# Optimization experiments

Hardware: AMD Instinct MI355X
Metric: run time of the kernel (lower is better)

## Reference

```python
import math
import jax, jax.numpy as jnp
from jax import lax

D_MODEL = 1024
BATCH = 8
SEQ = 2048
DEPTH = 1
DEC_BATCH = 32
DEC_SEQ = 32
PAST_LEN = 4096

CHUNK = 64
Q_BLOCK = 128
D_INNER = 2 * D_MODEL
SSM_HEAD_DIM = 64
SSM_HEADS = D_INNER // SSM_HEAD_DIM
SSM_GROUPS = 8
HEADS_PER_GROUP = SSM_HEADS // SSM_GROUPS
SSM_STATE = 128
CONV_WIDTH = 4
CONV_DIM = D_INNER + 2 * SSM_GROUPS * SSM_STATE
MLA_HEADS = 16
QK_NOPE = 128
QK_ROPE = 64
V_HEAD = 128
Q_RANK = 512
KV_RANK = 512
ROPE_THETA = 10000.0
ATTN_SCALE = (QK_NOPE + QK_ROPE) ** -0.5
D_FF = 4 * D_MODEL
RMS_EPS = 1e-6
LN_EPS = 1e-5
ALPHA = (2 * DEPTH) ** 0.25
BETA = (8 * DEPTH) ** -0.25
IN_SPLITS = [2 * D_MODEL,
             2 * D_MODEL + D_INNER,
             2 * D_MODEL + D_INNER + CONV_DIM,
             2 * D_MODEL + D_INNER + CONV_DIM + SSM_HEADS,
             2 * D_MODEL + D_INNER + CONV_DIM + SSM_HEADS + Q_RANK]
IN_COLS = 2 * D_MODEL + D_INNER + CONV_DIM + SSM_HEADS + Q_RANK + KV_RANK + QK_ROPE


def _rmsnorm(t):
    tf = t.astype(jnp.float32)
    return (tf * lax.rsqrt(jnp.mean(tf * tf, axis=-1, keepdims=True) + RMS_EPS)).astype(t.dtype)


def _layernorm(t, g, b):
    tf = t.astype(jnp.float32)
    mu = jnp.mean(tf, axis=-1, keepdims=True)
    var = jnp.mean(jnp.square(tf - mu), axis=-1, keepdims=True)
    return ((tf - mu) * lax.rsqrt(var + LN_EPS)).astype(t.dtype) * g + b


def _rope(t, pos):
    inv = ROPE_THETA ** (-jnp.arange(0, QK_ROPE, 2, dtype=jnp.float32) / QK_ROPE)
    ang = pos.astype(jnp.float32)[:, None] * inv[None, :]
    cos = jnp.cos(ang)[None, :, None, :].astype(t.dtype)
    sin = jnp.sin(ang)[None, :, None, :].astype(t.dtype)
    t1, t2 = jnp.split(t, 2, axis=-1)
    return jnp.concatenate([t1 * cos - t2 * sin, t1 * sin + t2 * cos], axis=-1)


def _causal_conv(xbc, conv_state, conv_w, conv_b):
    L = xbc.shape[1]
    xp = jnp.concatenate([conv_state, xbc], axis=1)
    out = conv_b + sum(xp[:, k:k + L] * conv_w[k] for k in range(CONV_WIDTH))
    return jax.nn.silu(out), xp[:, L:]


def _ssd(xh, dt, a, bm, cm, s0, chunk):
    bsz, L = xh.shape[:2]
    nc = L // chunk

    def blocks(t):
        return jnp.moveaxis(t.reshape(bsz, nc, chunk, *t.shape[2:]), 1, 0)

    causal = jnp.tril(jnp.ones((chunk, chunk), dtype=bool))[None, :, :, None, None]

    def step(s, inp):
        xc, dtc, bc, cc = inp
        dtype = xc.dtype
        acum = jnp.cumsum((dtc * a).astype(jnp.float32), axis=1)
        seg = jnp.where(causal, acum[:, :, None] - acum[:, None, :], -jnp.inf)
        xdt = xc * dtc[..., None]
        cb = jnp.einsum('bign,bjgn->bijg', cc, bc)
        y = jnp.einsum('bijg,bijgr,bjgrp->bigrp', cb, jnp.exp(seg).astype(dtype), xdt)
        y = y + jnp.einsum('bign,bgrpn->bigrp', cc, s) * jnp.exp(acum).astype(dtype)[..., None]
        w_end = jnp.exp(acum[:, -1:] - acum).astype(dtype)
        s_new = (s * jnp.exp(acum[:, -1]).astype(dtype)[..., None, None]
                 + jnp.einsum('bjgr,bjgn,bjgrp->bgrpn', w_end, bc, xdt))
        return s_new.astype(s.dtype), y

    s_fin, ys = lax.scan(step, s0, (blocks(xh), blocks(dt), blocks(bm), blocks(cm)))
    return jnp.moveaxis(ys, 0, 1).reshape(xh.shape), s_fin


def _mla_attend(q_nope, q_pe, ckv, kpe, w_uk, w_uv, q_pos, k_pos):
    q_lat = jnp.einsum('bqhd,chd->bqhc', q_nope, w_uk)
    s = (jnp.einsum('bqhc,bkc->bhqk', q_lat, ckv)
         + jnp.einsum('bqhr,bkr->bhqk', q_pe, kpe)).astype(jnp.float32) * ATTN_SCALE
    mask = (k_pos[None, :] // CHUNK) <= (q_pos[:, None] // CHUNK)
    p = jax.nn.softmax(jnp.where(mask[None, None], s, -jnp.inf), axis=-1).astype(ckv.dtype)
    o_lat = jnp.einsum('bhqk,bkc->bqhc', p, ckv)
    return jnp.einsum('bqhc,chv->bqhv', o_lat, w_uv)


def _layer(x, pos0, lp, past):
    bsz, L, _ = x.shape
    dtype = x.dtype
    proj = x @ lp['w_in']
    gate_pre, z, xbc, dt_raw, q_a, kv_a = jnp.split(proj, IN_SPLITS, axis=-1)
    g_ssm, g_mla = jnp.split(jax.nn.sigmoid(gate_pre + lp['b_gate']), 2, axis=-1)
    pos = pos0 + jnp.arange(L, dtype=jnp.int32)

    if past is None:
        conv_state = jnp.zeros((bsz, CONV_WIDTH - 1, CONV_DIM), dtype)
        s0 = jnp.zeros((bsz, SSM_GROUPS, HEADS_PER_GROUP, SSM_HEAD_DIM, SSM_STATE), dtype)
        chunk = CHUNK
    else:
        conv_state = past['conv']
        s0 = past['ssm'].reshape(bsz, SSM_GROUPS, HEADS_PER_GROUP, SSM_HEAD_DIM, SSM_STATE)
        chunk = L
    xbc, conv_new = _causal_conv(xbc, conv_state, lp['conv_w'], lp['conv_b'])
    xs, bm, cm = jnp.split(xbc, [D_INNER, D_INNER + SSM_GROUPS * SSM_STATE], axis=-1)
    xh = xs.reshape(bsz, L, SSM_GROUPS, HEADS_PER_GROUP, SSM_HEAD_DIM)
    bm = bm.reshape(bsz, L, SSM_GROUPS, SSM_STATE)
    cm = cm.reshape(bsz, L, SSM_GROUPS, SSM_STATE)
    dt = jax.nn.softplus(dt_raw + lp['dt_bias']).reshape(bsz, L, SSM_GROUPS, HEADS_PER_GROUP)
    a = -jnp.exp(lp['a_log']).reshape(SSM_GROUPS, HEADS_PER_GROUP)
    yh, s_fin = _ssd(xh, dt, a, bm, cm, s0, chunk)
    yh = yh + xh * lp['d_skip'].reshape(SSM_GROUPS, HEADS_PER_GROUP, 1)
    yg = (yh.reshape(bsz, L, D_INNER) * jax.nn.silu(z)).reshape(bsz, L, SSM_GROUPS, D_INNER // SSM_GROUPS)
    yg = _rmsnorm(yg).reshape(bsz, L, D_INNER) * lp['ssm_norm_g']
    y_ssm = yg @ lp['w_ssm_proj']

    q = ((_rmsnorm(q_a) * lp['q_norm_g']) @ lp['w_q_b']).reshape(bsz, L, MLA_HEADS, QK_NOPE + QK_ROPE)
    q_nope, q_pe = jnp.split(q, [QK_NOPE], axis=-1)
    q_pe = _rope(q_pe, pos)
    ckv, kpe = jnp.split(kv_a, [KV_RANK], axis=-1)
    ckv = _rmsnorm(ckv) * lp['kv_norm_g']
    kpe = _rope(kpe[:, :, None, :], pos)[:, :, 0, :]
    if past is None:
        def block(i):
            q0 = i * Q_BLOCK
            return _mla_attend(lax.dynamic_slice_in_dim(q_nope, q0, Q_BLOCK, axis=1),
                               lax.dynamic_slice_in_dim(q_pe, q0, Q_BLOCK, axis=1),
                               ckv, kpe, lp['w_uk'], lp['w_uv'],
                               q0 + jnp.arange(Q_BLOCK, dtype=jnp.int32), pos)
        o = lax.map(block, jnp.arange(L // Q_BLOCK, dtype=jnp.int32))
        o = jnp.moveaxis(o, 0, 1).reshape(bsz, L, MLA_HEADS * V_HEAD)
    else:
        ckv_all = jnp.concatenate([past['ckv'], ckv], axis=1)
        kpe_all = jnp.concatenate([past['kpe'], kpe], axis=1)
        k_pos = jnp.arange(ckv_all.shape[1], dtype=jnp.int32)
        o = _mla_attend(q_nope, q_pe, ckv_all, kpe_all, lp['w_uk'], lp['w_uv'], pos, k_pos)
        o = o.reshape(bsz, L, MLA_HEADS * V_HEAD)
    y_mla = o @ lp['w_mla_proj']

    mix = (g_ssm * y_ssm + g_mla * y_mla) @ lp['w_out']
    h = _layernorm(ALPHA * x + mix, lp['ln1_g'], lp['ln1_b'])
    ff = jnp.square(jax.nn.relu(h @ lp['w_up'])) @ lp['w_down']
    y = _layernorm(ALPHA * h + ff, lp['ln2_g'], lp['ln2_b'])
    s_fin = s_fin.reshape(bsz, SSM_HEADS, SSM_HEAD_DIM, SSM_STATE)
    return y, ckv, kpe, s_fin, conv_new


def setup_inputs(seed: int = 0) -> dict:
    key = jax.random.key(seed)
    ks = jax.random.split(key, 32)
    f32 = jnp.float32
    nrm = lambda k, shape, s: jax.random.normal(k, shape, f32) * s
    dt0 = jnp.exp(jax.random.uniform(ks[8], (DEPTH, SSM_HEADS), f32) * (math.log(0.1) - math.log(0.001)) + math.log(0.001))
    return {
        'x_prompt': nrm(ks[0], (BATCH, SEQ, D_MODEL), 1.0),
        'x_sample': nrm(ks[1], (DEC_BATCH, DEC_SEQ, D_MODEL), 1.0),
        'cache_ckv': nrm(ks[2], (DEPTH, DEC_BATCH, PAST_LEN, KV_RANK), 1.0),
        'cache_kpe': nrm(ks[3], (DEPTH, DEC_BATCH, PAST_LEN, QK_ROPE), 1.0),
        'state_ssm': nrm(ks[4], (DEPTH, DEC_BATCH, SSM_HEADS, SSM_HEAD_DIM, SSM_STATE), 0.5),
        'state_conv': nrm(ks[5], (DEPTH, DEC_BATCH, CONV_WIDTH - 1, CONV_DIM), 1.0),
        'w_in': nrm(ks[6], (DEPTH, D_MODEL, IN_COLS), D_MODEL ** -0.5),
        'b_gate': nrm(ks[7], (DEPTH, 2 * D_MODEL), 0.02),
        'conv_w': nrm(ks[9], (DEPTH, CONV_WIDTH, CONV_DIM), CONV_WIDTH ** -0.5),
        'conv_b': nrm(ks[10], (DEPTH, CONV_DIM), 0.02),
        'dt_bias': dt0 + jnp.log(-jnp.expm1(-dt0)),
        'a_log': jnp.log(jax.random.uniform(ks[11], (DEPTH, SSM_HEADS), f32, 1.0, 16.0)),
        'd_skip': 1.0 + nrm(ks[12], (DEPTH, SSM_HEADS), 0.02),
        'ssm_norm_g': 1.0 + nrm(ks[13], (DEPTH, D_INNER), 0.02),
        'w_ssm_proj': nrm(ks[14], (DEPTH, D_INNER, D_MODEL), BETA * D_INNER ** -0.5),
        'q_norm_g': 1.0 + nrm(ks[15], (DEPTH, Q_RANK), 0.02),
        'w_q_b': nrm(ks[16], (DEPTH, Q_RANK, MLA_HEADS * (QK_NOPE + QK_ROPE)), Q_RANK ** -0.5),
        'kv_norm_g': 1.0 + nrm(ks[17], (DEPTH, KV_RANK), 0.02),
        'w_uk': nrm(ks[18], (DEPTH, KV_RANK, MLA_HEADS, QK_NOPE), KV_RANK ** -0.5),
        'w_uv': nrm(ks[19], (DEPTH, KV_RANK, MLA_HEADS, V_HEAD), BETA * KV_RANK ** -0.5),
        'w_mla_proj': nrm(ks[20], (DEPTH, MLA_HEADS * V_HEAD, D_MODEL), BETA * (MLA_HEADS * V_HEAD) ** -0.5),
        'w_out': nrm(ks[21], (DEPTH, D_MODEL, D_MODEL), BETA * D_MODEL ** -0.5),
        'ln1_g': 1.0 + nrm(ks[22], (DEPTH, D_MODEL), 0.02),
        'ln1_b': nrm(ks[23], (DEPTH, D_MODEL), 0.02),
        'w_up': nrm(ks[24], (DEPTH, D_MODEL, D_FF), BETA * D_MODEL ** -0.5),
        'w_down': nrm(ks[25], (DEPTH, D_FF, D_MODEL), BETA * D_FF ** -0.5),
        'ln2_g': 1.0 + nrm(ks[26], (DEPTH, D_MODEL), 0.02),
        'ln2_b': nrm(ks[27], (DEPTH, D_MODEL), 0.02),
    }


def reference(x_prompt, x_sample, cache_ckv, cache_kpe, state_ssm, state_conv,
              w_in, b_gate, conv_w, conv_b, dt_bias, a_log, d_skip, ssm_norm_g, w_ssm_proj,
              q_norm_g, w_q_b, kv_norm_g, w_uk, w_uv, w_mla_proj, w_out,
              ln1_g, ln1_b, w_up, w_down, ln2_g, ln2_b):
    yp, ys = x_prompt, x_sample
    st_p, st_s = [], []
    for i in range(DEPTH):
        lp = dict(w_in=w_in[i], b_gate=b_gate[i], conv_w=conv_w[i], conv_b=conv_b[i],
                  dt_bias=dt_bias[i], a_log=a_log[i], d_skip=d_skip[i], ssm_norm_g=ssm_norm_g[i],
                  w_ssm_proj=w_ssm_proj[i], q_norm_g=q_norm_g[i], w_q_b=w_q_b[i],
                  kv_norm_g=kv_norm_g[i], w_uk=w_uk[i], w_uv=w_uv[i], w_mla_proj=w_mla_proj[i],
# ... rest of the reference not shown
```

## Files before the change

### kernel.hip

```cpp
#include <hip/hip_runtime.h>
#include <cstdio>
#include <cstdint>

#ifndef MK_PER_PHASE
#define MK_PER_PHASE 0
#endif

#ifndef DIAG_REP
#define DIAG_REP 0
#endif
#ifndef DIAG_DUP_G1
#define DIAG_DUP_G1 1
#define DIAG_DUP_G2 1
#define DIAG_DUP_SSD 1
#define DIAG_DUP_ATT 0
#define DIAG_SMODE 0
#define DIAG_PMODE 0
#endif
#define NREP(k) (((DIAG_REP >> (k)) & 1) ? 2 : 1)
#define LAS __attribute__((address_space(3)))
#define GAS __attribute__((address_space(1)))
typedef unsigned short bf16_t;
typedef short bf16x8 __attribute__((ext_vector_type(8)));
typedef float f32x4 __attribute__((ext_vector_type(4)));
// ... 585 lines not shown
                    const v4i16 lo = tr16(tp), hi = tr16(tp + 4 * SC);
                    a4 = __builtin_amdgcn_mfma_f32_16x16x32_bf16((bf16x8){lo[0], lo[1], lo[2], lo[3], hi[0], hi[1], hi[2], hi[3]}, xb[ks], a4, 0, 0, 0);
                }
                st[nt] = a4; }
        }
        __syncthreads();
        {
            bf16x8 mb[2];
#pragma unroll
            for (int ks = 0; ks < 2; ++ks) mb[ks] = *(LAS const bf16x8*)(lds + L_MM + (16 * it + c16) * SX + (32 * ks + 8 * g) * 2);
            const float ea = __expf(acum_i); const int i = 16 * it + c16;
            float ss = 0.f;
#pragma unroll
            for (int t2 = 0; t2 < 2; ++t2) { const int pt = 2 * half + t2;
                f32x4 y = acc3[t2] * ea;
#pragma unroll
                for (int ks = 0; ks < 2; ++ks) { LAS const unsigned char* tp = lds + L_XT + (32 * ks + 8 * g + (c16 >> 2)) * SX + (16 * pt + 4 * (c16 & 3)) * 2;
                    const v4i16 lo = tr16(tp), hi = tr16(tp + 4 * SX);
                    y = __builtin_amdgcn_mfma_f32_16x16x32_bf16((bf16x8){lo[0], lo[1], lo[2], lo[3], hi[0], hi[1], hi[2], hi[3]}, mb[ks], y, 0, 0, 0); }
                const u32x2 xi = *(LAS const u32x2*)(lds + L_XT + i * SX + (16 * pt + 4 * g) * 2); const u32x2 zz = t2 ? zc1 : zc0;
                const float y0 = (y[0] + d_h * bflo(xi.x)) * siluf_(bflo(zz.x)), y1 = (y[1] + d_h * bfhi(xi.x)) * siluf_(bfhi(zz.x)), y2 = (y[2] + d_h * bflo(xi.y)) * siluf_(bflo(zz.y)), y3 = (y[3] + d_h * bfhi(xi.y)) * siluf_(bfhi(zz.y));
                ss += (y0 * y0 + y1 * y1) + (y2 * y2 + y3 * y3);
                *(LAS u32x2*)(lds + L_YO + i * SX + (16 * pt + 4 * g) * 2) = (u32x2){pk2(y0, y1), pk2(y2, y3)};
            }
            ss += __shfl_xor(ss, 16); ss += __shfl_xor(ss, 32);
            if (g == 0) *(LAS float*)(lds + L_SCAL + half * 256 + i * 4) = ss;
#pragma unroll
            for (int nt = 0; nt < 4; ++nt) *(LAS u32x2*)(lds + L_SB + (16 * it + c16) * SC + (16 * (4 * half + nt) + 4 * g) * 2) = (u32x2){pk2(st[nt][0], st[nt][1]), pk2(st[nt][2], st[nt][3])};
        }
        __syncthreads();
        {
            const int row = tid >> 3, pc8 = tid & 7;
            if (row < nvalid) { const u32x4 v = *(LAS const u32x4*)(lds + L_YO + row * SX + pc8 * 16);
                *(u32x4*)((bf16_t*)(ws + WS_YZ) + (r0 + row) * 2048 + h * 64 + pc8 * 8) = v; }
            if (tid < nvalid) { LAS const float* pp = (LAS const float*)(lds + L_SCAL); ((float*)(ws + WS_SSQ))[(r0 + tid) * 32 + h] = pp[tid] + pp[64 + tid]; }
        }
    };
    for (int c = 0; c < nchunks; c += 2) { chunk(pfA, c); if (c + 1 < nchunks) chunk(pfB, c + 1); }
    {
        float* so = sample ? F.out + O_SSMS + ((size_t)(bb * 32 + h) * 64) * 128 : F.out + O_SSMP + ((size_t)(bb * 32 + h) * 64) * 128;
#pragma unroll
        for (int nt = 0; nt < 4; ++nt) *(f32x4*)(so + (size_t)(16 * it + c16) * 128 + 16 * (4 * half + nt) + 4 * g) = st[nt];
    }
    __syncthreads();
}

namespace att {
typedef float f32x16 __attribute__((ext_vector_type(16)));
typedef short v4i16 __attribute__((ext_vector_type(4)));
__device__ __forceinline__ v4i16 tr16(LAS const unsigned char* p) { return __builtin_amdgcn_ds_read_tr16_b64_v4i16((LAS v4i16*)p); }
constexpr float QSCALE = 0.07216878364870322f * 1.4426950408889634f;
constexpr int PK_STR = 400, PV_STR = 320, PK_BYTES = 64 * PK_STR, PV_BYTES = 64 * PV_STR, PBUF = PK_BYTES + PV_BYTES;
static_assert(2 * PBUF <= LDSCTL_OFF, "prompt attention LDS");
constexpr int SK_STR = 1040, SK_MAIN = 32 * SK_STR, SK_TAIL = 32 * 128, SK_BUF = SK_MAIN + SK_TAIL;
constexpr int SQ_STR = 528, SQ_WAVE = 16 * SQ_STR, SQ_OFF = 2 * SK_BUF;
static_assert(SQ_OFF + 8 * SQ_WAVE <= LDSCTL_OFF, "sample attention LDS");
__device__ __forceinline__ unsigned pkbf(float lo, float hi) { return pg8::cvt_pk_bf16(lo, hi); }
__device__ __forceinline__ void glds16(const void* gsrc, unsigned lds_dst) { unsigned keep;
    asm volatile("s_mov_b32 %0, m0\n\ts_mov_b32 m0, %2\n\ts_nop 0\n\tglobal_load_lds_dwordx4 %1, off\n\ts_mov_b32 m0, %0" : "=&s"(keep) : "v"(gsrc), "s"(lds_dst) : "memory"); }
__device__ __forceinline__ void glds16s(const void* sbase, unsigned voff, unsigned lds_dst) { unsigned keep;
    asm volatile("s_mov_b32 %0, m0\n\ts_mov_b32 m0, %2\n\ts_nop 4\n\tglobal_load_lds_dwordx4 %1, %3\n\ts_mov_b32 m0, %0" : "=&s"(keep) : "v"(voff), "s"(lds_dst), "s"(sbase) : "memory"); }
}

template <int MODE> __device__ __forceinline__ void attn_prompt_unit(Frame& F, int b, int h, int qb) {
    using namespace att;
    LAS unsigned char* lds = F.lds; unsigned char* ws = F.ws;
    int tid_o = F.tid; asm volatile("" : "+v"(tid_o));
    const int tid = tid_o, lane = tid & 63, w = F.wave, r32 = lane & 31, hi = lane >> 5, i16 = lane & 15, gi = lane >> 4;
    const bf16_t* qg = (const bf16_t*)(ws + WS_Q); const bf16_t* kn = (const bf16_t*)(ws + WS_KN); const bf16_t* vv = (const bf16_t*)(ws + WS_V); const bf16_t* kpe = (const bf16_t*)(ws + WS_KPER);
    const float* ct = (const float*)(ws + WS_ROPE); const float* st = ct + 2080 * 32;
    const size_t rowb = (size_t)b * SEQ;
    const int NT = 4 * qb + 4, my_last = 4 * qb + (w >> 1);
    bf16x8 qf[12];
    {
        const int pos = 256 * qb + 32 * w + r32; const bf16_t* qrow = qg + (rowb + pos) * 3072 + h * 192 + 8 * hi;
#pragma unroll
        for (int ks = 0; ks < 8; ++ks) { const u32x4 v = *(const u32x4*)(qrow + 16 * ks); u32x4 o;
#pragma unroll
            for (int e = 0; e < 4; ++e) o[e] = pkbf(bflo(v[e]) * QSCALE, bfhi(v[e]) * QSCALE);
            qf[ks] = __builtin_bit_cast(bf16x8, o); }
#pragma unroll
        for (int kp = 0; kp < 2; ++kp) {
            const u32x4 v1 = *(const u32x4*)(qrow + 128 + 16 * kp), v2 = *(const u32x4*)(qrow + 160 + 16 * kp);
            const float* cp = ct + pos * 32 + 16 * kp + 8 * hi; const float* sp = st + pos * 32 + 16 * kp + 8 * hi;
            const f32x4 c0 = *(const f32x4*)cp, c1 = *(const f32x4*)(cp + 4), s0 = *(const f32x4*)sp, s1 = *(const f32x4*)(sp + 4);
            float t1[8], t2[8], o1[8], o2[8];
#pragma unroll
            for (int e = 0; e < 4; ++e) { t1[2 * e] = bflo(v1[e]); t1[2 * e + 1] = bfhi(v1[e]); t2[2 * e] = bflo(v2[e]); t2[2 * e + 1] = bfhi(v2[e]); }
#pragma unroll
            for (int e = 0; e < 8; ++e) { const float c = (e < 4) ? c0[e & 3] : c1[e & 3], sn = (e < 4) ? s0[e & 3] : s1[e & 3];
                o1[e] = (t1[e] * c - t2[e] * sn) * QSCALE; o2[e] = (t1[e] * sn + t2[e] * c) * QSCALE; }
            qf[8 + kp] = __builtin_bit_cast(bf16x8, (u32x4){pkbf(o1[0], o1[1]), pkbf(o1[2], o1[3]), pkbf(o1[4], o1[5]), pkbf(o1[6], o1[7])});
            qf[10 + kp] = __builtin_bit_cast(bf16x8, (u32x4){pkbf(o2[0], o2[1]), pkbf(o2[2], o2[3]), pkbf(o2[4], o2[5]), pkbf(o2[6], o2[7])});
        }
    }
    f32x16 oT[4];
#pragma unroll
    for (int d = 0; d < 4; ++d)
#pragma unroll
        for (int r = 0; r < 16; ++r) oT[d][r] = 0.f;
    float m_run = -INFINITY, l_run = 0.f;
    u32x4 pk[3], pv[2];
    auto gload = [&](int t) {
        const size_t r0 = rowb + (size_t)t * 64;
#pragma unroll
        for (int i = 0; i < 3; ++i) { const int idx = tid + 512 * i, row = idx / 24, pc = idx % 24;
            pk[i] = (pc < 16) ? *(const u32x4*)(kn + (r0 + row) * 2048 + h * 128 + pc * 8) : *(const u32x4*)(kpe + (r0 + row) * 64 + (pc - 16) * 8); }
// ... 68 lines not shown
#undef PA_MMV
                }
            }
        }
        if (MODE != 1 && t + 1 < NT) lstore((t + 1) & 1);
        __syncthreads();
    }
    if (MODE != 0 && l_run != 12345.f) return;
    l_run += __shfl_xor(l_run, 32);
    const float rl = 1.0f / l_run;
    bf16_t* orow = (bf16_t*)(ws + WS_O) + (rowb + 256 * qb + 32 * w + r32) * 2048 + h * 128 + 4 * hi;
#pragma unroll
    for (int d = 0; d < 4; ++d)
#pragma unroll
        for (int u = 0; u < 4; ++u) *(u32x2*)(orow + 32 * d + 8 * u) = (u32x2){pkbf(oT[d][4 * u] * rl, oT[d][4 * u + 1] * rl), pkbf(oT[d][4 * u + 2] * rl, oT[d][4 * u + 3] * rl)};
}

template <int MODE> __device__ __forceinline__ void attn_sample_item(Frame& F, int b, int rg) {
    using namespace att;
    LAS unsigned char* lds = F.lds; unsigned char* ws = F.ws;
    int tid_o = F.tid; asm volatile("" : "+v"(tid_o));
    const int tid = tid_o, lane = tid & 63, w = F.wave, c16 = lane & 15, g = lane >> 4;
    const int hh = 4 * rg + (w >> 1), q0 = 16 * (w & 1);
    const bf16_t* cache = (const bf16_t*)(ws + WS_CACHE) + (size_t)b * KVLEN * 576;
    const float* ct = (const float*)(ws + WS_ROPE); const float* st = ct + 2080 * 32;
    __syncthreads();
    bf16x8 qf[10];
    {
        const int qrow = b * 32 + q0 + c16; const bf16_t* ql = (const bf16_t*)(ws + WS_QLAT) + (size_t)qrow * 8192 + hh * 512 + 8 * g;
        LAS unsigned char* qd = lds + SQ_OFF + w * SQ_WAVE + c16 * SQ_STR + 16 * g;
#pragma unroll
        for (int ks = 0; ks < 16; ++ks) { const u32x4 v = *(const u32x4*)(ql + 32 * ks); u32x4 o;
#pragma unroll
            for (int e = 0; e < 4; ++e) o[e] = pkbf(bflo(v[e]) * QSCALE, bfhi(v[e]) * QSCALE);
            if (ks < 10) qf[ks] = __builtin_bit_cast(bf16x8, o); else *(LAS u32x4*)(qd + (ks - 10) * 64) = o; }
        const bf16_t* qp = (const bf16_t*)(ws + WS_Q) + (size_t)(MP + qrow) * 3072 + hh * 192 + 128 + 8 * g;
        const u32x4 v1 = *(const u32x4*)qp, v2 = *(const u32x4*)(qp + 32);
        const int pidx = 2048 + q0 + c16; const float* cp = ct + pidx * 32 + 8 * g; const float* sp = st + pidx * 32 + 8 * g;
        const f32x4 c0 = *(const f32x4*)cp, c1 = *(const f32x4*)(cp + 4), s0 = *(const f32x4*)sp, s1 = *(const f32x4*)(sp + 4);
        float t1[8], t2[8], o1[8], o2[8];
#pragma unroll
        for (int e = 0; e < 4; ++e) { t1[2 * e] = bflo(v1[e]); t1[2 * e + 1] = bfhi(v1[e]); t2[2 * e] = bflo(v2[e]); t2[2 * e + 1] = bfhi(v2[e]); }
#pragma unroll
        for (int e = 0; e < 8; ++e) { const float c = (e < 4) ? c0[e & 3] : c1[e & 3], sn = (e < 4) ? s0[e & 3] : s1[e & 3];
            o1[e] = (t1[e] * c - t2[e] * sn) * QSCALE; o2[e] = (t1[e] * sn + t2[e] * c) * QSCALE; }
        *(LAS u32x4*)(qd + 6 * 64) = (u32x4){pkbf(o1[0], o1[1]), pkbf(o1[2], o1[3]), pkbf(o1[4], o1[5]), pkbf(o1[6], o1[7])};
        *(LAS u32x4*)(qd + 7 * 64) = (u32x4){pkbf(o2[0], o2[1]), pkbf(o2[2], o2[3]), pkbf(o2[4], o2[5]), pkbf(o2[6], o2[7])};
    }
    f32x4 oT[32];
#pragma unroll
    for (int c = 0; c < 32; ++c) oT[c] = (f32x4){0.f, 0.f, 0.f, 0.f};
    float m_run = -INFINITY, l_run = 0.f;
    const unsigned lds0 = (unsigned)(uintptr_t)lds;
    const unsigned voff_main = (unsigned)lane * 16u, voff_tail = (unsigned)(((lane >> 3) * 576 + 512 + (lane & 7) * 8) * 2);
    auto dma = [&](int t, int buf) {
        const unsigned long long src = (unsigned long long)(uintptr_t)(cache + (size_t)t * 32 * 576);
#pragma unroll
        for (int i = 0; i < 5; ++i) { const int p = w + 8 * i;
            if (p < 32) { const unsigned long long sb = src + (unsigned long long)p * 1152ull;
                glds16s((const void*)(uintptr_t)(((unsigned long long)(unsigned)__builtin_amdgcn_readfirstlane((unsigned)(sb >> 32)) << 32) | (unsigned)__builtin_amdgcn_readfirstlane((unsigned)sb)), voff_main, (unsigned)__builtin_amdgcn_readfirstlane(lds0 + buf * SK_BUF + p * SK_STR)); }
            else if (p < 36) { const unsigned long long sb = src + (unsigned long long)(8 * (p - 32)) * 1152ull;
                glds16s((const void*)(uintptr_t)(((unsigned long long)(unsigned)__builtin_amdgcn_readfirstlane((unsigned)(sb >> 32)) << 32) | (unsigned)__builtin_amdgcn_readfirstlane((unsigned)sb)), voff_tail, (unsigned)__builtin_amdgcn_readfirstlane(lds0 + buf * SK_BUF + SK_MAIN + (p - 32) * 1024)); } }
    };
    constexpr int NT = KVLEN / 32;
    dma(0, 0);
    asm volatile("s_waitcnt vmcnt(0)" ::: "memory");
    __syncthreads();
    for (int t = 0; t < NT; ++t) {
        if (t + 1 < NT) dma(t + 1, (t + 1) & 1);
        LAS const unsigned char* kb = lds + (t & 1) * SK_BUF;
        f32x4 sT[2];
        sT[0] = (f32x4){0.f, 0.f, 0.f, 0.f}; sT[1] = sT[0];
        {
            LAS const unsigned char* qlp = lds + SQ_OFF + w * SQ_WAVE + c16 * SQ_STR + 16 * g;
#define SB_KLD(ks, T) (((ks) < 16) ? *(LAS const bf16x8*)(kb + (16 * (T) + c16) * SK_STR + (32 * (ks) + 8 * g) * 2) : *(LAS const bf16x8*)(kb + SK_MAIN + (16 * (T) + c16) * 128 + (32 * ((ks) - 16) + 8 * g) * 2))
#define SB_LDB(dst, k0) do { dst[0] = SB_KLD((k0), 0); dst[1] = SB_KLD((k0), 1); dst[2] = SB_KLD((k0) + 1, 0); dst[3] = SB_KLD((k0) + 1, 1); } while (0)
#define SB_QF(ks) (((ks) < 10) ? qf[(ks) < 10 ? (ks) : 0] : *(LAS const bf16x8*)(qlp + ((ks) - 10) * 64))
#define SB_MMB(src, k0) do { const bf16x8 q0_ = SB_QF(k0), q1_ = SB_QF((k0) + 1); \
            sT[0] = __builtin_amdgcn_mfma_f32_16x16x32_bf16(src[0], q0_, sT[0], 0, 0, 0); sT[1] = __builtin_amdgcn_mfma_f32_16x16x32_bf16(src[1], q0_, sT[1], 0, 0, 0); \
            sT[0] = __builtin_amdgcn_mfma_f32_16x16x32_bf16(src[2], q1_, sT[0], 0, 0, 0); sT[1] = __builtin_amdgcn_mfma_f32_16x16x32_bf16(src[3], q1_, sT[1], 0, 0, 0); } while (0)
            bf16x8 ka[4], kc[4];
            SB_LDB(ka, 0);
#pragma unroll
            for (int bi = 0; bi < 9; bi += 2) {
                if (bi + 1 < 9) { SB_LDB(kc, 2 * (bi + 1)); } __builtin_amdgcn_sched_barrier(0);
                SB_MMB(ka, 2 * bi); __builtin_amdgcn_sched_barrier(0);
                if (bi + 2 < 9) { SB_LDB(ka, 2 * (bi + 2)); } __builtin_amdgcn_sched_barrier(0);
                if (bi + 1 < 9) { SB_MMB(kc, 2 * (bi + 1)); } __builtin_amdgcn_sched_barrier(0);
            }
#undef SB_KLD
#undef SB_LDB
#undef SB_QF
#undef SB_MMB
        }
        float mt = fmaxf(fmaxf(fmaxf(sT[0][0], sT[0][1]), fmaxf(sT[0][2], sT[0][3])), fmaxf(fmaxf(sT[1][0], sT[1][1]), fmaxf(sT[1][2], sT[1][3])));
        mt = fmaxf(mt, __shfl_xor(mt, 16)); mt = fmaxf(mt, __shfl_xor(mt, 32));
        if (__any(mt > m_run + 8.0f)) {
            const float m_new = fmaxf(m_run, mt); const float alpha = __builtin_amdgcn_exp2f(m_run - m_new); m_run = m_new; l_run *= alpha;
#pragma unroll
            for (int c = 0; c < 32; ++c) oT[c] = oT[c] * alpha;
        }
        float p[8];
#pragma unroll
        for (int T = 0; T < 2; ++T)
#pragma unroll
            for (int r = 0; r < 4; ++r) { p[4 * T + r] = __builtin_amdgcn_exp2f(sT[T][r] - m_run); l_run += p[4 * T + r]; }
        const bf16x8 pf = __builtin_bit_cast(bf16x8, (u32x4){pkbf(p[0], p[1]), pkbf(p[2], p[3]), pkbf(p[4], p[5]), pkbf(p[6], p[7])});
        {
            LAS const unsigned char* tp0 = kb + (4 * g + (c16 >> 2)) * SK_STR + (4 * (c16 & 3)) * 2;
#define SB_VLD(dst, c0) do { dst[0] = tr16(tp0 + (c0) * 32); dst[1] = tr16(tp0 + (c0) * 32 + 16 * SK_STR); dst[2] = tr16(tp0 + ((c0) + 1) * 32); dst[3] = tr16(tp0 + ((c0) + 1) * 32 + 16 * SK_STR); } while (0)
#define SB_VMM(src, c0) do { oT[(c0)] = __builtin_amdgcn_mfma_f32_16x16x32_bf16((bf16x8){src[0][0], src[0][1], src[0][2], src[0][3], src[1][0], src[1][1], src[1][2], src[1][3]}, pf, oT[(c0)], 0, 0, 0); \
                oT[(c0) + 1] = __builtin_amdgcn_mfma_f32_16x16x32_bf16((bf16x8){src[2][0], src[2][1], src[2][2], src[2][3], src[3][0], src[3][1], src[3][2], src[3][3]}, pf, oT[(c0) + 1], 0, 0, 0); } while (0)
            v4i16 va[4], vc[4];
            SB_VLD(va, 0);
#pragma unroll
            for (int cb = 0; cb < 16; cb += 2) {
                SB_VLD(vc, 2 * (cb + 1)); __builtin_amdgcn_sched_barrier(0);
                SB_VMM(va, 2 * cb); __builtin_amdgcn_sched_barrier(0);
                if (cb + 2 < 16) { SB_VLD(va, 2 * (cb + 2)); } __builtin_amdgcn_sched_barrier(0);
                SB_VMM(vc, 2 * (cb + 1)); __builtin_amdgcn_sched_barrier(0);
            }
#undef SB_VLD
#undef SB_VMM
        }
        asm volatile("s_waitcnt vmcnt(0)" ::: "memory");
        __syncthreads();
    }
    l_run += __shfl_xor(l_run, 16); l_run += __shfl_xor(l_run, 32);
// ... 47 lines not shown
template <int MODE> struct EpiRes {
    static constexpr bool PERM = true;
    const float* res0; const float* res1; float* out;
    __device__ __forceinline__ void operator()(const f32x4 (&acc)[2][2][4][2], const pg8::Unit& u, int wr, int wc, int fr, int fq) const {
        const int row0 = u.pm * 256 + wr * 64 + fr, col0 = u.pn * 256 + wc * 32 + 8 * fq;
#pragma unroll
        for (int ai = 0; ai < 2; ++ai)
#pragma unroll
            for (int m = 0; m < 4; ++m) { const int row = row0 + ai * 128 + m * 16;
                const float* rp = (MODE == 0 && row >= MP) ? res1 + (size_t)(row - MP) * 1024 : res0 + (size_t)row * 1024;
#pragma unroll
                for (int bj = 0; bj < 2; ++bj) { const int col = col0 + bj * 128;
                    const f32x4 x0 = *(const f32x4*)(rp + col), x1 = *(const f32x4*)(rp + col + 4);
                    *(f32x4*)(out + (size_t)row * 1024 + col) = x0 * ALPHA + acc[ai][bj][m][0]; *(f32x4*)(out + (size_t)row * 1024 + col + 4) = x1 * ALPHA + acc[ai][bj][m][1]; } }
    }
};
struct EpiRelu2 {
    static constexpr bool PERM = true;
    bf16_t* out;
    __device__ __forceinline__ void operator()(const f32x4 (&acc)[2][2][4][2], const pg8::Unit& u, int wr, int wc, int fr, int fq) const {
        bf16_t* p = out + (size_t)(u.pm * 256 + wr * 64 + fr) * 4096 + u.pn * 256 + wc * 32 + 8 * fq;
#pragma unroll
        for (int ai = 0; ai < 2; ++ai)
#pragma unroll
            for (int m = 0; m < 4; ++m)
#pragma unroll
                for (int bj = 0; bj < 2; ++bj) { f32x4 v0 = acc[ai][bj][m][0], v1 = acc[ai][bj][m][1];
#pragma unroll
                    for (int e = 0; e < 4; ++e) { const float a = fmaxf(v0[e], 0.f), b = fmaxf(v1[e], 0.f); v0[e] = a * a; v1[e] = b * b; }
                    *(u32x4*)(p + (size_t)(ai * 128 + m * 16) * 4096 + bj * 128) = (u32x4){pg8::cvt_pk_bf16(v0[0], v0[1]), pg8::cvt_pk_bf16(v0[2], v0[3]), pg8::cvt_pk_bf16(v1[0], v1[1]), pg8::cvt_pk_bf16(v1[2], v1[3])}; }
    }
};
template <bool FINAL> __device__ __forceinline__ void ln_rows(Frame& F, const float* src, const float* gam, const float* bet, float* dstf, bf16_t* dstb) {
    const int gw = F.vcu * NWAVES + F.wave, NGW = F.G * NWAVES, lane = F.lane;
    f32x4 gg[4], bb[4];
#pragma unroll
    for (int j = 0; j < 4; ++j) { gg[j] = *(const f32x4*)(gam + 4 * lane + 256 * j); bb[j] = *(const f32x4*)(bet + 4 * lane + 256 * j); }
    for (int m = gw; m < M; m += NGW) {
        const float* r = src + (size_t)m * 1024; f32x4 v[4]; float s = 0.f;
#pragma unroll
        for (int j = 0; j < 4; ++j) { v[j] = *(const f32x4*)(r + 4 * lane + 256 * j); s += (v[j].x + v[j].y) + (v[j].z + v[j].w); }
        const float mean = wave_sum(s) * (1.f / 1024.f); float s2 = 0.f;
#pragma unroll
        for (int j = 0; j < 4; ++j) { v[j] = v[j] - mean; s2 += (v[j].x * v[j].x + v[j].y * v[j].y) + (v[j].z * v[j].z + v[j].w * v[j].w); }
        const float rstd = 1.f / sqrtf(wave_sum(s2) * (1.f / 1024.f) + LN_EPS);
        float* of = FINAL ? ((m < MP) ? F.out + O_YP + (size_t)m * 1024 : F.out + O_YS + (size_t)(m - MP) * 1024) : dstf + (size_t)m * 1024;
#pragma unroll
        for (int j = 0; j < 4; ++j) { const f32x4 o = v[j] * rstd * gg[j] + bb[j]; *(f32x4*)(of + 4 * lane + 256 * j) = o;
            if (!FINAL) *(u32x2*)(dstb + (size_t)m * 1024 + 4 * lane + 256 * j) = (u32x2){pk2(o.x, o.y), pk2(o.z, o.w)}; }
    }
}
__device__ __forceinline__ void yz_norm_item(Frame& F, const float* gain, int pm) {
    const int lane = F.lane; unsigned char* ws = F.ws;
    for (int rr = F.wave; rr < 256; rr += NWAVES) {
        const size_t row = (size_t)pm * 256 + rr; bf16_t* p = (bf16_t*)(ws + WS_YZ) + row * 2048; const float* sq = (const float*)(ws + WS_SSQ) + row * 32;
#pragma unroll
        for (int i = 0; i < 4; ++i) { const int ch = lane * 8 + 512 * i, grp = ch >> 8;
            const f32x4 q4 = *(const f32x4*)(sq + 4 * grp); const float rs = 1.0f / sqrtf(((q4.x + q4.y) + (q4.z + q4.w)) * (1.0f / 256.0f) + RMS_EPS);
            const u32x4 v = *(const u32x4*)(p + ch); const f32x4 g0 = *(const f32x4*)(gain + ch), g1 = *(const f32x4*)(gain + ch + 4);
            *(u32x4*)(p + ch) = (u32x4){pk2(bflo(v[0]) * rs * g0[0], bfhi(v[0]) * rs * g0[1]), pk2(bflo(v[1]) * rs * g0[2], bfhi(v[1]) * rs * g0[3]),
                                        pk2(bflo(v[2]) * rs * g1[0], bfhi(v[2]) * rs * g1[1]), pk2(bflo(v[3]) * rs * g1[2], bfhi(v[3]) * rs * g1[3])}; }
    }
}


__device__ __forceinline__ void sgemm_tile(Frame& F, const bf16_t* a0, int lda, const bf16_t* b0, int ldb, int K, float (&v)[8]) {
    int tid_o = F.tid; asm volatile("" : "+v"(tid_o));
    const int tid = tid_o, lane = tid & 63, w = F.wave, c16 = lane & 15, g = lane >> 4;
    const int kw = K >> 3, nks = kw >> 5;
    const bf16_t* ap = a0 + (size_t)c16 * lda + w * kw + 8 * g;
    const bf16_t* bp = b0 + (size_t)c16 * ldb + w * kw + 8 * g;
    f32x4 acc[4][4];
#pragma unroll
    for (int i = 0; i < 4; ++i)
#pragma unroll
        for (int j = 0; j < 4; ++j) acc[i][j] = (f32x4){0.f, 0.f, 0.f, 0.f};
    bf16x8 af[4], bfr[4], an[4], bn[4];
#pragma unroll
    for (int i = 0; i < 4; ++i) { af[i] = *(const bf16x8*)(ap + (size_t)i * 16 * lda); bfr[i] = *(const bf16x8*)(bp + (size_t)i * 16 * ldb); }
    for (int ks = 0; ks < nks; ++ks) {
        const int kn = (ks + 1 < nks) ? (ks + 1) * 32 : ks * 32;
#pragma unroll
        for (int i = 0; i < 4; ++i) { an[i] = *(const bf16x8*)(ap + (size_t)i * 16 * lda + kn); bn[i] = *(const bf16x8*)(bp + (size_t)i * 16 * ldb + kn); }
#pragma unroll
        for (int i = 0; i < 4; ++i)
#pragma unroll
            for (int j = 0; j < 4; ++j) acc[i][j] = __builtin_amdgcn_mfma_f32_16x16x32_bf16(af[i], bfr[j], acc[i][j], 0, 0, 0);
#pragma unroll
        for (int i = 0; i < 4; ++i) { af[i] = an[i]; bfr[i] = bn[i]; }
    }
    __syncthreads();
    LAS float* slab = (LAS float*)(F.lds + w * 16384);
#pragma unroll
    for (int i = 0; i < 4; ++i)
#pragma unroll
        for (int j = 0; j < 4; ++j)
#pragma unroll
            for (int r = 0; r < 4; ++r) slab[(16 * i + 4 * g + r) * 64 + 16 * j + c16] = acc[i][j][r];
    __syncthreads();
    const int row = tid >> 3, c8 = tid & 7;
    f32x4 s0 = (f32x4){0.f, 0.f, 0.f, 0.f}, s1 = s0;
#pragma unroll
    for (int ww = 0; ww < 8; ++ww) { LAS const float* p = (LAS const float*)(F.lds + ww * 16384) + row * 64 + c8 * 8; s0 = s0 + *(LAS const f32x4*)p; s1 = s1 + *(LAS const f32x4*)(p + 4); }
    v[0] = s0[0]; v[1] = s0[1]; v[2] = s0[2]; v[3] = s0[3]; v[4] = s1[0]; v[5] = s1[1]; v[6] = s1[2]; v[7] = s1[3];
}

constexpr int N_PHASES = 11;
__global__ void __launch_bounds__(NTHREADS, 2) fwd_kernel(Args args) {
    extern __shared__ __attribute__((aligned(16))) unsigned char lds_raw[];
    Frame F;
    F.lds = (LAS unsigned char*)lds_raw;
    F.tid = threadIdx.x; F.lane = F.tid & 63; F.wave = __builtin_amdgcn_readfirstlane(F.tid >> 6);
    F.G = gridDim.x; { const int bx = blockIdx.x; F.vcu = (F.G % 8 == 0) ? (bx % 8) * (F.G / 8) + bx / 8 : bx; }
    F.ws = args.ws; F.out = args.out;
    unsigned* ctl = (unsigned*)(args.ws + WS_CTL);
    volatile LAS unsigned* MISC = (volatile LAS unsigned*)(F.lds + MISC_OFF);
    for (int u = F.tid; u < (LDS_BYTES - LDSCTL_OFF) / 4; u += NTHREADS) ((LAS unsigned*)(F.lds + LDSCTL_OFF))[u] = 0u;
    __syncthreads();
    XcdBarrier bar; bar.bar = ctl + CW_BAR; bar.x = 0; bar.st = nullptr;
#if !MK_PER_PHASE
    bar = xcd_barrier_post(ctl + CW_BAR, MISC + 8);
#define GRID_BAR() xcd_barrier(bar)
#else
#define GRID_BAR() do {} while (0)
#endif
    const int lo = args.ph_lo, hi = args.ph_hi;
#define IN(k) (lo <= (k) && (k) < hi)
#define BOTH(k) (IN(k) && IN((k) + 1))

    if (IN(0)) { for (int rep = 0; rep < NREP(0); ++rep) { p0_prologue(F, args); if (BOTH(0)) GRID_BAR(); } }
    if (IN(1)) {
        unsigned char* ws = args.ws;
        {
            pg8::SegOrder S; S.nseg = 1; S.G = F.G; S.c = (int)blockIdx.x; S.dup = 1;
            S.s[0] = pg8::Seg{(const char*)(ws + WS_XB), (const char*)(ws + WS_WIN), M / 256, NPROJ / 256, 0, (M / 256) * (NPROJ / 256), (size_t)256 * 1024 * 2, (size_t)256 * 1024 * 2};
            S.total = S.s[0].count; S.dup = DIAG_DUP_G1;
            EpiProj E{ws, args.out};
            pg8::gemm_phase<EpiProj, pg8::SegOrder>(F.lds, 1024, 1024, 1024, S, E);
        }
        {
            pg8::WqlOrder S{(const char*)(ws + WS_WUKB), (const char*)(ws + WS_BQL), F.G, (int)blockIdx.x};
            bf16_t* wq = (bf16_t*)(ws + WS_WQL); EpiStore E{wq, wq, wq, wq, 512, 512, 512, 512};
            pg8::gemm_phase<EpiStore, pg8::WqlOrder>(F.lds, 256, 2048, 256, S, E);
        }
        if (BOTH(1)) GRID_BAR();
    }
    if (IN(2)) { p1b_rows(F, args);
        for (int item = F.vcu; item < (M / 64) * 8; item += F.G) conv_item(F, args, item);
        if (BOTH(2)) GRID_BAR(); }
    if (IN(3)) {
        unsigned char* ws = args.ws;
        for (int item = F.vcu; item < 1280 + (DIAG_DUP_SSD == 2 ? 1280 : DIAG_DUP_SSD == 3 ? 256 : DIAG_DUP_SSD == 4 ? 1024 : 0); item += F.G) ssd_item(F, args, item < 1280 ? item : (DIAG_DUP_SSD == 4 ? item - 1024 : item - 1280));
        {
            pg8::SegOrder S; S.nseg = 4; S.G = F.G; S.c = (int)blockIdx.x; S.dup = DIAG_DUP_G2;
            const size_t pt = (size_t)256 * 512 * 2;
            S.s[0] = pg8::Seg{(const char*)(ws + WS_QAN), (const char*)(ws + WS_WQ), M / 256, 12, 0, (M / 256) * 12, pt, pt};
            S.s[1] = pg8::Seg{(const char*)(ws + WS_CKVN), (const char*)(ws + WS_WUK), MP / 256, 8, 816, 512, pt, pt};
            S.s[2] = pg8::Seg{(const char*)(ws + WS_CKVN), (const char*)(ws + WS_WUV), MP / 256, 8, 1328, 512, pt, pt};
            S.s[3] = pg8::Seg{(const char*)(ws + WS_QAN) + (size_t)MP * 512 * 2, (const char*)(ws + WS_WQL), MS / 256, 32, 1840, 128, pt, pt};
            S.total = 1968;
            EpiStore E{(bf16_t*)(ws + WS_Q), (bf16_t*)(ws + WS_KN), (bf16_t*)(ws + WS_V), (bf16_t*)(ws + WS_QLAT), 3072, 2048, 2048, 8192};
            pg8::gemm_phase<EpiStore, pg8::SegOrder>(F.lds, 512, 512, 512, S, E);
        }
        if (BOTH(3)) GRID_BAR();
    }
    if (IN(4)) for (int rep = 0; rep < NREP(4); ++rep) {
        const int NITEMS = 128 + 1024 + (rep ? 0 : M / 256);
        for (;;) {
            __syncthreads();
            if (F.tid == 0) MISC[0] = __hip_atomic_fetch_add(ctl + CW_QUEUE + 64 * rep, 1u, __ATOMIC_RELAXED, __HIP_MEMORY_SCOPE_AGENT);
            __syncthreads();
            int item = (int)MISC[0];
            if (item >= NITEMS + (DIAG_PMODE ? 1024 : 0)) break;
            if (DIAG_PMODE && item >= NITEMS) { const int j = item - NITEMS, qb = 7 - (j >> 7), bh = j & 127; attn_prompt_unit<(DIAG_PMODE == 3 ? 0 : DIAG_PMODE)>(F, bh >> 4, bh & 15, qb); continue; }
            if (item < 128) attn_sample_item<0>(F, item >> 2, item & 3);
            else if (item < 1152) { const int j = item - 128, qb = 7 - (j >> 7), bh = j & 127; attn_prompt_unit<0>(F, bh >> 4, bh & 15, qb); }
            else yz_norm_item(F, args.in[13], item - 1152);
        }
        if (BOTH(4)) GRID_BAR();
    }
    if (IN(5)) for (int rep = 0; rep < NREP(5); ++rep) {
        unsigned char* ws = args.ws;
        MixOrder S{(const char*)(ws + WS_YZ), (const char*)(ws + WS_WSSM), (const char*)(ws + WS_O), (const char*)(ws + WS_WMLA), F.G, (int)blockIdx.x};
        EpiMix E{(const bf16_t*)(ws + WS_G), args.in[7], (float*)(ws + WS_T1), (bf16_t*)(ws + WS_U)};
        pg8::gemm_phase<EpiMix, MixOrder>(F.lds, 2048, 2048, 2048, S, E);
        for (int tile = F.vcu; tile < 256; tile += F.G) {
            const int rt = tile >> 4, ctile = tile & 15, row = MP + rt * 64 + (F.tid >> 3), col = ctile * 64 + (F.tid & 7) * 8;
            const bf16_t* gp = (const bf16_t*)(ws + WS_G) + (size_t)row * 2048 + col; const float* bg = args.in[7] + col;
            float v[8], r1[8];
            sgemm_tile(F, (const bf16_t*)(ws + WS_YZ) + (size_t)(MP + rt * 64) * 2048, 2048, (const bf16_t*)(ws + WS_WSSM) + (size_t)(ctile * 64) * 2048, 2048, 2048, v);
            { const u32x4 gv = *(const u32x4*)gp;
#pragma unroll
              for (int e = 0; e < 8; ++e) { const float gg = (e & 1) ? bfhi(gv[e >> 1]) : bflo(gv[e >> 1]); r1[e] = sigmoidf_(gg + bg[e]) * v[e]; } }
            sgemm_tile(F, (const bf16_t*)(ws + WS_O) + (size_t)(MP + rt * 64) * 2048, 2048, (const bf16_t*)(ws + WS_WMLA) + (size_t)(ctile * 64) * 2048, 2048, 2048, v);
            { const u32x4 gv = *(const u32x4*)(gp + 1024);
#pragma unroll
              for (int e = 0; e < 8; ++e) { const float gg = (e & 1) ? bfhi(gv[e >> 1]) : bflo(gv[e >> 1]); r1[e] += sigmoidf_(gg + bg[1024 + e]) * v[e]; } }
            *(u32x4*)((bf16_t*)(ws + WS_U) + (size_t)row * 1024 + col) = (u32x4){pk2(r1[0], r1[1]), pk2(r1[2], r1[3]), pk2(r1[4], r1[5]), pk2(r1[6], r1[7])};
        }
        if (BOTH(5)) GRID_BAR();
    }
    if (IN(6)) for (int rep = 0; rep < NREP(6); ++rep) {
        unsigned char* ws = args.ws;
        pg8::SegOrder S; S.nseg = 1; S.G = F.G; S.c = (int)blockIdx.x; S.dup = 1;
        S.s[0] = pg8::Seg{(const char*)(ws + WS_U), (const char*)(ws + WS_WOUT), MP / 256, 4, 0, (MP / 256) * 4, (size_t)256 * 1024 * 2, (size_t)256 * 1024 * 2}; S.total = S.s[0].count;
        EpiRes<0> E{args.in[0], args.in[1], (float*)(ws + WS_HF)};
        pg8::gemm_phase<EpiRes<0>, pg8::SegOrder>(F.lds, 1024, 1024, 1024, S, E);
        for (int tile = F.vcu; tile < 256; tile += F.G) {
            const int rt = tile >> 4, ctile = tile & 15, row = MP + rt * 64 + (F.tid >> 3), col = ctile * 64 + (F.tid & 7) * 8;
            float v[8];
            sgemm_tile(F, (const bf16_t*)(ws + WS_U) + (size_t)(MP + rt * 64) * 1024, 1024, (const bf16_t*)(ws + WS_WOUT) + (size_t)(ctile * 64) * 1024, 1024, 1024, v);
            const float* xr = args.in[1] + (size_t)(row - MP) * 1024 + col; const f32x4 x0 = *(const f32x4*)xr, x1 = *(const f32x4*)(xr + 4);
            float* op = (float*)(ws + WS_HF) + (size_t)row * 1024 + col;
            *(f32x4*)op = (f32x4){x0[0] * ALPHA + v[0], x0[1] * ALPHA + v[1], x0[2] * ALPHA + v[2], x0[3] * ALPHA + v[3]};
            *(f32x4*)(op + 4) = (f32x4){x1[0] * ALPHA + v[4], x1[1] * ALPHA + v[5], x1[2] * ALPHA + v[6], x1[3] * ALPHA + v[7]};
        }
        if (BOTH(6)) GRID_BAR();
    }
    if (IN(7)) { ln_rows<false>(F, (const float*)(args.ws + WS_HF), args.in[22], args.in[23], (float*)(args.ws + WS_HF), (bf16_t*)(args.ws + WS_HB)); if (BOTH(7)) GRID_BAR(); }
    if (IN(8)) for (int rep = 0; rep < NREP(8); ++rep) {
        unsigned char* ws = args.ws;
        pg8::SegOrder S; S.nseg = 1; S.G = F.G; S.c = (int)blockIdx.x; S.dup = 1;
        S.s[0] = pg8::Seg{(const char*)(ws + WS_HB), (const char*)(ws + WS_WUP), M / 256, 16, 0, (M / 256) * 16, (size_t)256 * 1024 * 2, (size_t)256 * 1024 * 2}; S.total = S.s[0].count;
        EpiRelu2 E{(bf16_t*)(ws + WS_A1)};
        pg8::gemm_phase<EpiRelu2, pg8::SegOrder>(F.lds, 1024, 1024, 1024, S, E);
        if (BOTH(8)) GRID_BAR();
    }
    if (IN(9)) for (int rep = 0; rep < NREP(9); ++rep) {
        unsigned char* ws = args.ws;
        pg8::SegOrder S; S.nseg = 1; S.G = F.G; S.c = (int)blockIdx.x; S.dup = 1;
// ... 43 lines not shown
```

Measured before the change: 2.016 ms.

## Pin sample attention to even CUs, split norm into finer items, repad K LDS

```diff
diff --git a/kernel.hip b/kernel.hip
--- a/kernel.hip
+++ b/kernel.hip
@@ -661,7 +661,7 @@
 constexpr float QSCALE = 0.07216878364870322f * 1.4426950408889634f;
 constexpr int PK_STR = 400, PV_STR = 320, PK_BYTES = 64 * PK_STR, PV_BYTES = 64 * PV_STR, PBUF = PK_BYTES + PV_BYTES;
 static_assert(2 * PBUF <= LDSCTL_OFF, "prompt attention LDS");
-constexpr int SK_STR = 1040, SK_MAIN = 32 * SK_STR, SK_TAIL = 32 * 128, SK_BUF = SK_MAIN + SK_TAIL;
+constexpr int SK_STR = 1056, SK_MAIN = 32 * SK_STR, SK_TAIL = 32 * 128, SK_BUF = SK_MAIN + SK_TAIL;
 constexpr int SQ_STR = 528, SQ_WAVE = 16 * SQ_STR, SQ_OFF = 2 * SK_BUF;
 static_assert(SQ_OFF + 8 * SQ_WAVE <= LDSCTL_OFF, "sample attention LDS");
 __device__ __forceinline__ unsigned pkbf(float lo, float hi) { return pg8::cvt_pk_bf16(lo, hi); }
@@ -836,14 +836,14 @@
     for (int c = 0; c < 32; ++c) oT[c] = (f32x4){0.f, 0.f, 0.f, 0.f};
     float m_run = -INFINITY, l_run = 0.f;
     const unsigned lds0 = (unsigned)(uintptr_t)lds;
-    const unsigned voff_main = (unsigned)lane * 16u, voff_tail = (unsigned)(((lane >> 3) * 576 + 512 + (lane & 7) * 8) * 2);
+    const unsigned voff_main = (unsigned)lane * 16u, voff_tail = (unsigned)(((lane & 31) * 576 + 512 + (lane >> 5) * 8) * 2);
     auto dma = [&](int t, int buf) {
         const unsigned long long src = (unsigned long long)(uintptr_t)(cache + (size_t)t * 32 * 576);
 #pragma unroll
         for (int i = 0; i < 5; ++i) { const int p = w + 8 * i;
             if (p < 32) { const unsigned long long sb = src + (unsigned long long)p * 1152ull;
                 glds16s((const void*)(uintptr_t)(((unsigned long long)(unsigned)__builtin_amdgcn_readfirstlane((unsigned)(sb >> 32)) << 32) | (unsigned)__builtin_amdgcn_readfirstlane((unsigned)sb)), voff_main, (unsigned)__builtin_amdgcn_readfirstlane(lds0 + buf * SK_BUF + p * SK_STR)); }
-            else if (p < 36) { const unsigned long long sb = src + (unsigned long long)(8 * (p - 32)) * 1152ull;
+            else if (p < 36) { const unsigned long long sb = src + (unsigned long long)(p - 32) * 32ull;
                 glds16s((const void*)(uintptr_t)(((unsigned long long)(unsigned)__builtin_amdgcn_readfirstlane((unsigned)(sb >> 32)) << 32) | (unsigned)__builtin_amdgcn_readfirstlane((unsigned)sb)), voff_tail, (unsigned)__builtin_amdgcn_readfirstlane(lds0 + buf * SK_BUF + SK_MAIN + (p - 32) * 1024)); } }
     };
     constexpr int NT = KVLEN / 32;
@@ -857,7 +857,7 @@
         sT[0] = (f32x4){0.f, 0.f, 0.f, 0.f}; sT[1] = sT[0];
         {
             LAS const unsigned char* qlp = lds + SQ_OFF + w * SQ_WAVE + c16 * SQ_STR + 16 * g;
-#define SB_KLD(ks, T) (((ks) < 16) ? *(LAS const bf16x8*)(kb + (16 * (T) + c16) * SK_STR + (32 * (ks) + 8 * g) * 2) : *(LAS const bf16x8*)(kb + SK_MAIN + (16 * (T) + c16) * 128 + (32 * ((ks) - 16) + 8 * g) * 2))
+#define SB_KLD(ks, T) (((ks) < 16) ? *(LAS const bf16x8*)(kb + (16 * (T) + c16) * SK_STR + (32 * (ks) + 8 * g) * 2) : *(LAS const bf16x8*)(kb + SK_MAIN + (4 * ((ks) - 16) + g) * 512 + (16 * (T) + c16) * 16))
 #define SB_LDB(dst, k0) do { dst[0] = SB_KLD((k0), 0); dst[1] = SB_KLD((k0), 1); dst[2] = SB_KLD((k0) + 1, 0); dst[3] = SB_KLD((k0) + 1, 1); } while (0)
 #define SB_QF(ks) (((ks) < 10) ? qf[(ks) < 10 ? (ks) : 0] : *(LAS const bf16x8*)(qlp + ((ks) - 10) * 64))
 #define SB_MMB(src, k0) do { const bf16x8 q0_ = SB_QF(k0), q1_ = SB_QF((k0) + 1); \
@@ -1011,17 +1011,24 @@
 }
 __device__ __forceinline__ void yz_norm_item(Frame& F, const float* gain, int pm) {
     const int lane = F.lane; unsigned char* ws = F.ws;
-    for (int rr = F.wave; rr < 256; rr += NWAVES) {
-        const size_t row = (size_t)pm * 256 + rr; bf16_t* p = (bf16_t*)(ws + WS_YZ) + row * 2048; const float* sq = (const float*)(ws + WS_SSQ) + row * 32;
-#pragma unroll
-        for (int i = 0; i < 4; ++i) { const int ch = lane * 8 + 512 * i, grp = ch >> 8;
-            const f32x4 q4 = *(const f32x4*)(sq + 4 * grp); const float rs = 1.0f / sqrtf(((q4.x + q4.y) + (q4.z + q4.w)) * (1.0f / 256.0f) + RMS_EPS);
-            const u32x4 v = *(const u32x4*)(p + ch); const f32x4 g0 = *(const f32x4*)(gain + ch), g1 = *(const f32x4*)(gain + ch + 4);
-            *(u32x4*)(p + ch) = (u32x4){pk2(bflo(v[0]) * rs * g0[0], bfhi(v[0]) * rs * g0[1]), pk2(bflo(v[1]) * rs * g0[2], bfhi(v[1]) * rs * g0[3]),
-                                        pk2(bflo(v[2]) * rs * g1[0], bfhi(v[2]) * rs * g1[1]), pk2(bflo(v[3]) * rs * g1[2], bfhi(v[3]) * rs * g1[3])}; }
-    }
-}
-
+    f32x4 g0[4], g1[4];
+#pragma unroll
+    for (int i = 0; i < 4; ++i) { const int ch = lane * 8 + 512 * i; g0[i] = *(const f32x4*)(gain + ch); g1[i] = *(const f32x4*)(gain + ch + 4); }
+#pragma unroll 1
+    for (int hb = 0; hb < 4; ++hb) {
+        u32x4 v[2][4]; f32x4 q4[2][4];
+#pragma unroll
+        for (int r = 0; r < 2; ++r) { const size_t row = (size_t)pm * 64 + F.wave * 8 + hb * 2 + r; const bf16_t* p = (const bf16_t*)(ws + WS_YZ) + row * 2048; const float* sq = (const float*)(ws + WS_SSQ) + row * 32;
+#pragma unroll
+            for (int i = 0; i < 4; ++i) { const int ch = lane * 8 + 512 * i; v[r][i] = *(const u32x4*)(p + ch); q4[r][i] = *(const f32x4*)(sq + 4 * (ch >> 8)); } }
+#pragma unroll
+        for (int r = 0; r < 2; ++r) { const size_t row = (size_t)pm * 64 + F.wave * 8 + hb * 2 + r; bf16_t* p = (bf16_t*)(ws + WS_YZ) + row * 2048;
+#pragma unroll
+            for (int i = 0; i < 4; ++i) { const int ch = lane * 8 + 512 * i; const f32x4 q = q4[r][i]; const float rs = 1.0f / sqrtf(((q.x + q.y) + (q.z + q.w)) * (1.0f / 256.0f) + RMS_EPS); const u32x4 x = v[r][i];
+                *(u32x4*)(p + ch) = (u32x4){pk2(bflo(x[0]) * rs * g0[i][0], bfhi(x[0]) * rs * g0[i][1]), pk2(bflo(x[1]) * rs * g0[i][2], bfhi(x[1]) * rs * g0[i][3]),
+                                            pk2(bflo(x[2]) * rs * g1[i][0], bfhi(x[2]) * rs * g1[i][1]), pk2(bflo(x[3]) * rs * g1[i][2], bfhi(x[3]) * rs * g1[i][3])}; } }
+    }
+}
 
 __device__ __forceinline__ void sgemm_tile(Frame& F, const bf16_t* a0, int lda, const bf16_t* b0, int ldb, int K, float (&v)[8]) {
     int tid_o = F.tid; asm volatile("" : "+v"(tid_o));
@@ -1124,17 +1131,19 @@
         if (BOTH(3)) GRID_BAR();
     }
     if (IN(4)) for (int rep = 0; rep < NREP(4); ++rep) {
-        const int NITEMS = 128 + 1024 + (rep ? 0 : M / 256);
+        constexpr int NNORM = M / 64;
+        const int NITEMS = 128 + NNORM + 1024;
+        bool pinned = (F.vcu & 1) == 0 && (F.vcu >> 1) < 128;
         for (;;) {
             __syncthreads();
-            if (F.tid == 0) MISC[0] = __hip_atomic_fetch_add(ctl + CW_QUEUE + 64 * rep, 1u, __ATOMIC_RELAXED, __HIP_MEMORY_SCOPE_AGENT);
+            if (F.tid == 0) MISC[0] = pinned ? (unsigned)(F.vcu >> 1) : 128u + __hip_atomic_fetch_add(ctl + CW_QUEUE + 64 * rep, 1u, __ATOMIC_RELAXED, __HIP_MEMORY_SCOPE_AGENT);
             __syncthreads();
-            int item = (int)MISC[0];
-            if (item >= NITEMS + (DIAG_PMODE ? 1024 : 0)) break;
-            if (DIAG_PMODE && item >= NITEMS) { const int j = item - NITEMS, qb = 7 - (j >> 7), bh = j & 127; attn_prompt_unit<(DIAG_PMODE == 3 ? 0 : DIAG_PMODE)>(F, bh >> 4, bh & 15, qb); continue; }
+            pinned = false;
+            const int item = (int)MISC[0];
+            if (item >= NITEMS) break;
             if (item < 128) attn_sample_item<0>(F, item >> 2, item & 3);
-            else if (item < 1152) { const int j = item - 128, qb = 7 - (j >> 7), bh = j & 127; attn_prompt_unit<0>(F, bh >> 4, bh & 15, qb); }
-            else yz_norm_item(F, args.in[13], item - 1152);
+            else if (item < 128 + NNORM) yz_norm_item(F, args.in[13], item - 128);
+            else { const int j = item - 128 - NNORM, qb = 7 - (j >> 7), bh = j & 127; attn_prompt_unit<0>(F, bh >> 4, bh & 15, qb); }
         }
         if (BOTH(4)) GRID_BAR();
     }
```

Measured after the change: 1.913 ms. -5.1%, faster.
